# Kernel optimization log

Hardware: AMD Instinct MI355X
Metric: run time of the kernel (lower is better)

## Reference

```python
import math
import jax, jax.numpy as jnp
from jax import lax
import numpy as np


D_MODEL = 1024
BATCH = 4
SEQ = 8192
DEPTH = 1

MLSTM_HEADS = 4
MLSTM_WIDTH = D_MODEL
MLSTM_VDIM = MLSTM_WIDTH // MLSTM_HEADS
MLSTM_QKDIM = MLSTM_VDIM // 2
MLSTM_CONV = 4
MLSTM_CHUNK = 64
S5_WIDTH = D_MODEL // 2
S5_GROUP = 16
S5_GROUPS = S5_WIDTH // S5_GROUP
S5_STATE = 64
S5_DT_MIN = 1e-3
S5_DT_MAX = 1e-1
FFN_HIDDEN = ((8 * D_MODEL // 3 + 127) // 128) * 128
FFN_CONV = 3
ALPHA = (2.0 * DEPTH) ** 0.25
BETA = (8.0 * DEPTH) ** -0.25
LN_EPS = 1e-5
IN_SIZES = (MLSTM_WIDTH, MLSTM_WIDTH, MLSTM_HEADS, MLSTM_HEADS, S5_WIDTH, D_MODEL, D_MODEL)
IN_WIDTH = sum(IN_SIZES)
IN_SPLITS = tuple(int(s) for s in np.cumsum(IN_SIZES)[:-1])
F_OFF = 2 * MLSTM_WIDTH + MLSTM_HEADS


def _standardize(x):
    xf = x.astype(jnp.float32)
    mu = jnp.mean(xf, axis=-1, keepdims=True)
    var = jnp.mean(jnp.square(xf - mu), axis=-1, keepdims=True)
    return ((xf - mu) * lax.rsqrt(var + LN_EPS)).astype(x.dtype)


def _layer_norm(x, gain, bias):
    return _standardize(x) * gain + bias


def _causal_dwconv(x, w, b):
    K = w.shape[0]
    S = x.shape[1]
    xp = jnp.pad(x, ((0, 0), (K - 1, 0), (0, 0)))
    y = b
    for j in range(K):
        y = y + w[j] * xp[:, j:j + S]
    return y


def _mlstm_chunkwise(q, k, v, i_pre, f_pre):
    Bsz, H, S, dk = q.shape
    dv = v.shape[-1]
    L = MLSTM_CHUNK
    nc = S // L
    f32 = jnp.float32
    q = q.astype(f32) * (MLSTM_QKDIM ** -0.5)
    k = k.astype(f32)
    v = v.astype(f32)
    ig = i_pre.astype(f32)
    logf = jax.nn.log_sigmoid(f_pre.astype(f32))

    def to_chunks(a):
        return jnp.moveaxis(a.reshape((Bsz, H, nc, L) + a.shape[3:]), 2, 0)

    causal = jnp.tril(jnp.ones((L, L), dtype=bool))

    def step(carry, xs):
        C, n, m = carry
        qb, kb, vb, ib, fb = xs
        b = jnp.cumsum(fb, axis=-1)
        D = b[..., :, None] - b[..., None, :] + ib[..., None, :]
        D = jnp.where(causal, D, -jnp.inf)
        inter = b + m[..., None]
        m_t = jnp.maximum(inter, jnp.max(D, axis=-1))
        wmat = jnp.exp(D - m_t[..., None])
        sc_inter = jnp.exp(inter - m_t)
        s = jnp.einsum('bhtd,bhsd->bhts', qb, kb) * wmat
        num = jnp.einsum('bhts,bhsv->bhtv', s, vb) + sc_inter[..., None] * jnp.einsum('bhtd,bhdv->bhtv', qb, C)
        den = jnp.sum(s, axis=-1) + sc_inter * jnp.einsum('bhtd,bhd->bht', qb, n)
        h = num / jnp.maximum(jnp.abs(den), jnp.exp(-m_t))[..., None]
        b_last = b[..., -1]
        g = b_last[..., None] - b + ib
        m_new = jnp.maximum(b_last + m, jnp.max(g, axis=-1))
        wk = jnp.exp(g - m_new[..., None])
        decay = jnp.exp(b_last + m - m_new)
        kw = kb * wk[..., None]
        C_new = decay[..., None, None] * C + jnp.einsum('bhsd,bhsv->bhdv', kw, vb)
        n_new = decay[..., None] * n + jnp.sum(kw, axis=2)
        return (C_new, n_new, m_new), h

    init = (jnp.zeros((Bsz, H, dk, dv), f32), jnp.zeros((Bsz, H, dk), f32), jnp.zeros((Bsz, H), f32))
    _, hc = lax.scan(step, init, (to_chunks(q), to_chunks(k), to_chunks(v), to_chunks(ig), to_chunks(logf)))
    return jnp.moveaxis(hc, 0, 2).reshape(Bsz, H, S, dv)


def _s5_ssm(u, lam_re, lam_im, log_dt, b_re, b_im, c_re, c_im, d):
    Bsz, S, W = u.shape
    f32 = jnp.float32
    uf = u.astype(f32)
    lam_re = lam_re.astype(f32)
    lam_im = lam_im.astype(f32)
    dt = jnp.exp(log_dt.astype(f32))[:, None]
    mag = jnp.exp(lam_re * dt)
    ar = mag * jnp.cos(lam_im * dt)
    ai = mag * jnp.sin(lam_im * dt)
    den = lam_re * lam_re + lam_im * lam_im
    zr = ((ar - 1.0) * lam_re + ai * lam_im) / den
    zi = (ai * lam_re - (ar - 1.0) * lam_im) / den
    bbr = zr[..., None] * b_re - zi[..., None] * b_im
    bbi = zr[..., None] * b_im + zi[..., None] * b_re
    ug = uf.reshape(Bsz, S, S5_GROUPS, S5_GROUP)
    bu_r = jnp.einsum('bsgc,gpc->bsgp', ug, bbr)
    bu_i = jnp.einsum('bsgc,gpc->bsgp', ug, bbi)
    a_r = jnp.broadcast_to(ar, bu_r.shape)
    a_i = jnp.broadcast_to(ai, bu_r.shape)

    def combine(e1, e2):
        a1r, a1i, b1r, b1i = e1
        a2r, a2i, b2r, b2i = e2
        return (a1r * a2r - a1i * a2i,
                a1r * a2i + a1i * a2r,
                a2r * b1r - a2i * b1i + b2r,
                a2r * b1i + a2i * b1r + b2i)

    _, _, xr, xi = lax.associative_scan(combine, (a_r, a_i, bu_r, bu_i), axis=1)
    y = jnp.einsum('gcp,bsgp->bsgc', c_re, xr) - jnp.einsum('gcp,bsgp->bsgc', c_im, xi)
    y = y.reshape(Bsz, S, W) + d * uf
    return y.astype(u.dtype)


def _hybrid_mixer(h, w_in, b_in, w_mlstm_conv, b_mlstm_conv, w_mlstm_q, w_mlstm_k, mlstm_norm_gain,
                  w_mlstm_down, s5_lam_re, s5_lam_im, s5_log_dt, s5_b_re, s5_b_im, s5_c_re, s5_c_im,
                  s5_d, w_s5_glu, w_mix_out):
    Bsz, S, _ = h.shape
    proj = h @ w_in + b_in
    xm, om, ip, fp, us, ga, gb = jnp.split(proj, IN_SPLITS, axis=-1)
    xc = jax.nn.silu(_causal_dwconv(xm, w_mlstm_conv, b_mlstm_conv)).reshape(Bsz, S, MLSTM_HEADS, MLSTM_VDIM)
    q = jnp.einsum('bshc,hcd->bhsd', xc, w_mlstm_q)
    k = jnp.einsum('bshc,hcd->bhsd', xc, w_mlstm_k)
    v = xm.reshape(Bsz, S, MLSTM_HEADS, MLSTM_VDIM).transpose(0, 2, 1, 3)
    hm = _mlstm_chunkwise(q, k, v, ip.transpose(0, 2, 1), fp.transpose(0, 2, 1))
    hm = _standardize(hm).transpose(0, 2, 1, 3).reshape(Bsz, S, MLSTM_WIDTH).astype(h.dtype)
    y_a = (hm * mlstm_norm_gain * jax.nn.sigmoid(om)) @ w_mlstm_down
    ys = jax.nn.gelu(_s5_ssm(us, s5_lam_re, s5_lam_im, s5_log_dt, s5_b_re, s5_b_im, s5_c_re, s5_c_im, s5_d))
    val, gate = jnp.split(ys @ w_s5_glu, 2, axis=-1)
    y_b = val * jax.nn.sigmoid(gate)
    y = jax.nn.sigmoid(ga) * y_a + jax.nn.sigmoid(gb) * y_b
    return y @ w_mix_out


def _conv_glu_ffn(h, w_ffn_up, w_ffn_conv, b_ffn_conv, w_ffn_down):
    val, gate = jnp.split(h @ w_ffn_up, 2, axis=-1)
    gate = jax.nn.gelu(_causal_dwconv(gate, w_ffn_conv, b_ffn_conv))
    return (gate * val) @ w_ffn_down


def setup_inputs(seed: int = 0) -> dict:
    key = jax.random.key(seed)
    ks = iter(jax.random.split(key, 40))
    f32 = jnp.float32
    L = DEPTH

    def nrm(shape, scale):
        return scale * jax.random.normal(next(ks), shape, f32)

    x = nrm((BATCH, SEQ, D_MODEL), 1.0)
    c = nrm((BATCH, D_MODEL), 1.0)
    w_ada = nrm((L, D_MODEL, 6 * D_MODEL), 0.5 * D_MODEL ** -0.5)
    b_ada = nrm((L, 6 * D_MODEL), 0.02)
    w_in = nrm((L, D_MODEL, IN_WIDTH), D_MODEL ** -0.5)
    f_bias = jnp.linspace(3.0, 6.0, MLSTM_HEADS, dtype=f32)
    b_in = nrm((L, IN_WIDTH), 0.02).at[:, F_OFF:F_OFF + MLSTM_HEADS].add(f_bias)
    w_mlstm_conv = nrm((L, MLSTM_CONV, MLSTM_WIDTH), MLSTM_CONV ** -0.5)
    b_mlstm_conv = nrm((L, MLSTM_WIDTH), 0.02)
    w_mlstm_q = nrm((L, MLSTM_HEADS, MLSTM_VDIM, MLSTM_QKDIM), MLSTM_VDIM ** -0.5)
    w_mlstm_k = nrm((L, MLSTM_HEADS, MLSTM_VDIM, MLSTM_QKDIM), MLSTM_VDIM ** -0.5)
    mlstm_norm_gain = 1.0 + nrm((L, MLSTM_WIDTH), 0.02)
    w_mlstm_down = nrm((L, MLSTM_WIDTH, D_MODEL), MLSTM_WIDTH ** -0.5)
    s5_lam_re = -0.5 + nrm((L, S5_GROUPS, S5_STATE), 0.01)
    s5_lam_im = math.pi * jnp.arange(S5_STATE, dtype=f32) + nrm((L, S5_GROUPS, S5_STATE), 0.01)
    s5_log_dt = math.log(S5_DT_MIN) + jax.random.uniform(next(ks), (L, S5_GROUPS), f32) * (math.log(S5_DT_MAX) - math.log(S5_DT_MIN))
    s5_b_re = nrm((L, S5_GROUPS, S5_STATE, S5_GROUP), (2.0 * S5_GROUP) ** -0.5)
    s5_b_im = nrm((L, S5_GROUPS, S5_STATE, S5_GROUP), (2.0 * S5_GROUP) ** -0.5)
    s5_c_re = nrm((L, S5_GROUPS, S5_GROUP, S5_STATE), (2.0 * S5_STATE) ** -0.5)
    s5_c_im = nrm((L, S5_GROUPS, S5_GROUP, S5_STATE), (2.0 * S5_STATE) ** -0.5)
    s5_d = nrm((L, S5_WIDTH), 1.0)
    w_s5_glu = nrm((L, S5_WIDTH, 2 * D_MODEL), S5_WIDTH ** -0.5)
    w_mix_out = nrm((L, D_MODEL, D_MODEL), BETA * D_MODEL ** -0.5)
    ln1_gain = 1.0 + nrm((L, D_MODEL), 0.02)
    ln1_bias = nrm((L, D_MODEL), 0.02)
    w_ffn_up = nrm((L, D_MODEL, 2 * FFN_HIDDEN), D_MODEL ** -0.5)
    w_ffn_conv = nrm((L, FFN_CONV, FFN_HIDDEN), FFN_CONV ** -0.5)
    b_ffn_conv = nrm((L, FFN_HIDDEN), 0.02)
    w_ffn_down = nrm((L, FFN_HIDDEN, D_MODEL), BETA * FFN_HIDDEN ** -0.5)
    ln2_gain = 1.0 + nrm((L, D_MODEL), 0.02)
    ln2_bias = nrm((L, D_MODEL), 0.02)
    return {'x': x, 'c': c, 'w_ada': w_ada, 'b_ada': b_ada, 'w_in': w_in, 'b_in': b_in,
            'w_mlstm_conv': w_mlstm_conv, 'b_mlstm_conv': b_mlstm_conv, 'w_mlstm_q': w_mlstm_q,
            'w_mlstm_k': w_mlstm_k, 'mlstm_norm_gain': mlstm_norm_gain, 'w_mlstm_down': w_mlstm_down,
            's5_lam_re': s5_lam_re, 's5_lam_im': s5_lam_im, 's5_log_dt': s5_log_dt, 's5_b_re': s5_b_re,
            's5_b_im': s5_b_im, 's5_c_re': s5_c_re, 's5_c_im': s5_c_im, 's5_d': s5_d, 'w_s5_glu': w_s5_glu,
            'w_mix_out': w_mix_out, 'ln1_gain': ln1_gain, 'ln1_bias': ln1_bias, 'w_ffn_up': w_ffn_up,
            'w_ffn_conv': w_ffn_conv, 'b_ffn_conv': b_ffn_conv, 'w_ffn_down': w_ffn_down,
            'ln2_gain': ln2_gain, 'ln2_bias': ln2_bias}


def reference(x, c, w_ada, b_ada, w_in, b_in, w_mlstm_conv, b_mlstm_conv, w_mlstm_q, w_mlstm_k,
              mlstm_norm_gain, w_mlstm_down, s5_lam_re, s5_lam_im, s5_log_dt, s5_b_re, s5_b_im,
              s5_c_re, s5_c_im, s5_d, w_s5_glu, w_mix_out, ln1_gain, ln1_bias, w_ffn_up, w_ffn_conv,
              b_ffn_conv, w_ffn_down, ln2_gain, ln2_bias):
    c_act = jax.nn.silu(c)
    for l in range(DEPTH):
        mod = c_act @ w_ada[l] + b_ada[l]
        sh1, sc1, g1, sh2, sc2, g2 = [m[:, None, :] for m in jnp.split(mod, 6, axis=-1)]
        h = _standardize(x) * (1.0 + sc1) + sh1
        mix = _hybrid_mixer(h, w_in[l], b_in[l], w_mlstm_conv[l], b_mlstm_conv[l], w_mlstm_q[l],
                            w_mlstm_k[l], mlstm_norm_gain[l], w_mlstm_down[l], s5_lam_re[l],
                            s5_lam_im[l], s5_log_dt[l], s5_b_re[l], s5_b_im[l], s5_c_re[l],
                            s5_c_im[l], s5_d[l], w_s5_glu[l], w_mix_out[l])
        x = _layer_norm(ALPHA * x + (1.0 + g1) * mix, ln1_gain[l], ln1_bias[l])
        h = _standardize(x) * (1.0 + sc2) + sh2
# ... rest of the reference not shown
```

## Files before the change

kernel.hip:

```cpp
#include <hip/hip_runtime.h>
#include <hip/hip_cooperative_groups.h>
#include <cstdio>
#include <cstdint>
namespace cg = cooperative_groups;

#define DI __device__ __forceinline__
typedef unsigned short bf16_t;
typedef short bf16x8 __attribute__((ext_vector_type(8)));
typedef float f32x4 __attribute__((ext_vector_type(4)));

constexpr int T_ = 32768, S_ = 8192, FH = 2816;
constexpr size_t U_ = 67108864;
constexpr float ALPHA_ = 1.189207115002721f;

constexpr size_t OFF_WIN = 0;
constexpr size_t OFF_WQK = OFF_WIN + 9437184;
constexpr size_t OFF_WDN = OFF_WQK + 524288;
constexpr size_t OFF_WGL = OFF_WDN + 2097152;
constexpr size_t OFF_WMX = OFF_WGL + 2097152;
constexpr size_t OFF_WUP = OFF_WMX + 2097152;
constexpr size_t OFF_WFD = OFF_WUP + 11534336;
constexpr size_t OFF_MOD = OFF_WFD + 5767168;
constexpr size_t OFF_APOW = OFF_MOD + 98304;
constexpr size_t OFF_BBAR = OFF_APOW + 1064960;
// ... 399 lines not shown
                float4 sh = *(const float4*)(mb + c), sc = *(const float4*)(mb + 1024 + c);
                f32x4 o;
                o[0] = (vv[rr][4 * i] - mean) * rstd * (1.f + sc.x) + sh.x;
                o[1] = (vv[rr][4 * i + 1] - mean) * rstd * (1.f + sc.y) + sh.y;
                o[2] = (vv[rr][4 * i + 2] - mean) * rstd * (1.f + sc.z) + sh.z;
                o[3] = (vv[rr][4 * i + 3] - mean) * rstd * (1.f + sc.w) + sh.w;
                *(uint2*)(h1 + (size_t)row * 1024 + c) = pk4(o);
#pragma unroll
                for (int e = 0; e < 4; ++e) {
                    const float4 w0 = gw0[i * 4 + e], w1 = gw1[i * 4 + e];
                    ga[0] += o[e] * w0.x; ga[1] += o[e] * w0.y; ga[2] += o[e] * w0.z; ga[3] += o[e] * w0.w;
                    ga[4] += o[e] * w1.x; ga[5] += o[e] * w1.y; ga[6] += o[e] * w1.z; ga[7] += o[e] * w1.w;
                }
            }
#pragma unroll
            for (int j = 0; j < 8; ++j) ga[j] = wsum(ga[j]);
            if (lane < 8) {
                float val = ga[0];
#pragma unroll
                for (int j = 1; j < 8; ++j) val = (lane == j) ? ga[j] : val;
                val += p.in[5][2048 + lane];
                const int b = row >> 13, sidx = row & 8191;
                if (lane < 4) ig[(size_t)(b * 4 + lane) * 8192 + sidx] = val;
                else lf[(size_t)(b * 4 + lane - 4) * 8192 + sidx] = logsig(val);
            }
        }
    }
    const float2* apow = (const float2*)(ws + OFF_APOW);
    const float2* bbar = (const float2*)(ws + OFF_BBAR);
    const float* cre = p.in[17];
    const float* cim = p.in[18];
    const int gtid = blockIdx.x * 512 + fresh_tid(), gstr = gridDim.x * 512;
    bf16_t* emat = (bf16_t*)(ws + OFF_EMAT);
    for (int idx = gtid; idx < 32 * 128 * 128; idx += gstr) {
        const int g = idx >> 14, m = (idx >> 7) & 127, k8 = idx & 127;
        const int pp = m & 63, j = k8 >> 1, c20 = (k8 & 1) * 8;
        const float2 a = apow[(size_t)(g * 64 + pp) * 65 + (63 - j)];
        const float4* bp = (const float4*)(bbar + (size_t)(g * 64 + pp) * 16 + c20);
        float o[8];
#pragma unroll
        for (int e = 0; e < 4; ++e) {
            float4 b2 = bp[e];
            o[2 * e] = (m < 64) ? (a.x * b2.x - a.y * b2.y) : (a.x * b2.y + a.y * b2.x);
            o[2 * e + 1] = (m < 64) ? (a.x * b2.z - a.y * b2.w) : (a.x * b2.w + a.y * b2.z);
        }
        *(uint4*)(emat + (size_t)idx * 8) = make_uint4(pk2(o[0], o[1]), pk2(o[2], o[3]), pk2(o[4], o[5]), pk2(o[6], o[7]));
    }
}

struct EpiIn {
    const float* bin; bf16_t *xm, *xmT, *og, *sga, *sgb, *us;
    DI void operator()(const f32x4 (&acc)[2][2][4][2], const pg8::Unit& u, int wr, int wc, int fr, int fq) const {
        const int pn = u.pn;
        int boff, c0, slot;
        if (pn < 4) { boff = 0; c0 = 0; slot = 0; }
        else if (pn < 8) { boff = 1024; c0 = 1024; slot = 0; }
        else if (pn < 10) { boff = 2056; c0 = 2048; slot = 0; }
        else if (pn < 14) { boff = 2568; c0 = 2560; slot = 1; }
        else { boff = 3592; c0 = 3584; slot = 2; }
        const int colb = pn * 256 + wc * 32 + 8 * fq - c0;
        f32x4 bia[2][2];
#pragma unroll
        for (int bj = 0; bj < 2; ++bj) { bia[bj][0] = *(const f32x4*)(bin + boff + colb + bj * 128); bia[bj][1] = *(const f32x4*)(bin + boff + colb + bj * 128 + 4); }
        const int t0 = u.pm * 256 + wr * 64 + fr;
        if (pn < 4) {
#pragma unroll
            for (int i = 0; i < 16; ++i) {
                const int ai = TILE_AI(i), m = TILE_M(i), bj = TILE_BJ(i);
                const int t = t0 + ai * 128 + m * 16, col = colb + bj * 128;
                const f32x4 v0 = acc[ai][bj][m][0] + bia[bj][0], v1 = acc[ai][bj][m][1] + bia[bj][1];
                *(uint4*)(xm + (size_t)t * 1024 + col) = pk8(v0, v1);
                const int b = t >> 13, sidx = t & 8191;
                bf16_t* tp = xmT + ((((size_t)(b * 4 + (col >> 8)) * 128 + (sidx >> 6)) * 256 + (col & 255)) * 64) + (sidx & 63);
#pragma unroll
                for (int r = 0; r < 4; ++r) { *tp = f2bf(v0[r]); tp += 64; asm volatile("" : "+v"(tp)); }
#pragma unroll
                for (int r = 0; r < 4; ++r) { *tp = f2bf(v1[r]); tp += 64; asm volatile("" : "+v"(tp)); }
            }
        } else if (pn == 8 || pn == 9) {
#pragma unroll
            for (int i = 0; i < 16; ++i) {
                const int ai = TILE_AI(i), m = TILE_M(i), bj = TILE_BJ(i);
                const int t = t0 + ai * 128 + m * 16, col = colb + bj * 128;
                *(uint4*)(us + (size_t)t * 512 + col) = pk8(acc[ai][bj][m][0] + bia[bj][0], acc[ai][bj][m][1] + bia[bj][1]);
            }
        } else {
            unsigned char* dst = (unsigned char*)og + (size_t)slot * U_;
#pragma unroll
            for (int i = 0; i < 16; ++i) {
                const int ai = TILE_AI(i), m = TILE_M(i), bj = TILE_BJ(i);
                const int t = t0 + ai * 128 + m * 16, col = colb + bj * 128;
                f32x4 v0 = acc[ai][bj][m][0] + bia[bj][0], v1 = acc[ai][bj][m][1] + bia[bj][1];
#pragma unroll
                for (int r = 0; r < 4; ++r) { v0[r] = sigm(v0[r]); v1[r] = sigm(v1[r]); }
                *(uint2*)(dst + (size_t)t * 1024 + col) = make_uint2(pk4u8(v0), pk4u8(v1));
            }
        }
    }
};

DI void s5_tables_late(const Params& p, const int gtid, const int gstr) {
    unsigned char* ws = p.ws;
    const float2* apow = (const float2*)(ws + OFF_APOW);
    const float2* bbar = (const float2*)(ws + OFF_BBAR);
    const float* cre = p.in[17];
    const float* cim = p.in[18];
    bf16_t* kc = (bf16_t*)(ws + OFF_KC);
    for (int idx = gtid; idx < 32 * 64 * 16 * 2; idx += gstr) {
        const int g = idx >> 11, tau = (idx >> 5) & 63, c = (idx >> 1) & 15, c20 = (idx & 1) * 8;
        float sacc[8];
#pragma unroll
        for (int e = 0; e < 8; ++e) sacc[e] = 0.f;
#pragma unroll 4
        for (int pp = 0; pp < 64; ++pp) {
            const float cr = cre[(size_t)(g * 16 + c) * 64 + pp], ci = cim[(size_t)(g * 16 + c) * 64 + pp];
            const float2 a = apow[(size_t)(g * 64 + pp) * 65 + tau];
            const float wr_ = cr * a.x - ci * a.y, wi_ = cr * a.y + ci * a.x;
            const float4* bp = (const float4*)(bbar + (size_t)(g * 64 + pp) * 16 + c20);
#pragma unroll
            for (int e = 0; e < 4; ++e) { float4 b2 = bp[e]; sacc[2 * e] += wr_ * b2.x - wi_ * b2.y; sacc[2 * e + 1] += wr_ * b2.z - wi_ * b2.w; }
        }
        *(uint4*)(kc + (((size_t)(g * 64 + tau) * 16 + c) * 16 + c20)) = make_uint4(pk2(sacc[0], sacc[1]), pk2(sacc[2], sacc[3]), pk2(sacc[4], sacc[5]), pk2(sacc[6], sacc[7]));
    }
    bf16_t* cmat = (bf16_t*)(ws + OFF_CMAT);
    for (int idx = gtid; idx < 32 * 1024 * 16; idx += gstr) {
        const int g = idx >> 14, m = (idx >> 4) & 1023, kk0 = (idx & 15) * 8;
        const int t = m >> 4, c = m & 15, p0 = kk0 & 63;
        const float4* crp = (const float4*)(cre + (size_t)(g * 16 + c) * 64 + p0);
        const float4* cip = (const float4*)(cim + (size_t)(g * 16 + c) * 64 + p0);
        float4 cr0 = crp[0], cr1 = crp[1], ci0 = cip[0], ci1 = cip[1];
        const float crv[8] = {cr0.x, cr0.y, cr0.z, cr0.w, cr1.x, cr1.y, cr1.z, cr1.w};
        const float civ[8] = {ci0.x, ci0.y, ci0.z, ci0.w, ci1.x, ci1.y, ci1.z, ci1.w};
        float o[8];
#pragma unroll
        for (int e = 0; e < 8; ++e) {
            const float2 a = apow[(size_t)(g * 64 + p0 + e) * 65 + t + 1];
            o[e] = (kk0 < 64) ? (crv[e] * a.x - civ[e] * a.y) : -(crv[e] * a.y + civ[e] * a.x);
        }
        *(uint4*)(cmat + (size_t)idx * 8) = make_uint4(pk2(o[0], o[1]), pk2(o[2], o[3]), pk2(o[4], o[5]), pk2(o[6], o[7]));
    }
}

DI void phase3(const Params& p, unsigned char* smem, const int tid, const int vb, const int nvb) {
    unsigned char* ws = p.ws;
    const bf16_t* us = (const bf16_t*)(ws + 7 * U_);
    const bf16_t* emat = (const bf16_t*)(ws + OFF_EMAT);
    float* ebuf = (float*)((unsigned char*)p.out + (size_t)48 * 1048576);
    const bf16_t* xm = (const bf16_t*)(ws + 2 * U_);
    bf16_t* xc = (bf16_t*)(ws + 1 * U_);
    for (int it = vb; it < 256; it += nvb) {
        const int g = it >> 3, nt = (it >> 1) & 3, kh = it & 1;
        f32x4 acc[4][4];
        auto lb = [=](int r, int k) -> uint4 { return *(const uint4*)(us + ((size_t)((nt * 128 + r) * 64 + ((k + kh * 512) >> 4))) * 512 + g * 16 + (k & 15)); };
        gemm_tile(smem, tid, 8, RowMajor{emat + (size_t)g * 128 * 1024 + kh * 512, 1024}, lb, acc);
        epi_loop(acc, tid, [&](const int epi_f, const int epi_t, const f32x4 accv) __attribute__((always_inline)) {
            const int f = epi_f, n = nt * 128 + epi_t;
            *(f32x4*)(ebuf + (size_t)kh * 2097152 + ((size_t)n * 32 + g) * 128 + f) = accv;
        });
    }
    if (blockIdx.x >= 128) s5_tables_late(p, (blockIdx.x - 128) * 512 + fresh_tid(), (gridDim.x - 128) * 512);
    for (int i0 = vb; i0 < 512; i0 += nvb) {
        const int cgp = tid & 127, half = tid >> 7;
        const int t0 = i0 * 64 + half * 32, s0 = t0 & 8191;
        const int c0 = cgp * 8;
        float w[4][8], bb[8];
#pragma unroll
        for (int j = 0; j < 4; ++j)
#pragma unroll
            for (int e = 0; e < 8; ++e) w[j][e] = p.in[6][j * 1024 + c0 + e];
#pragma unroll
        for (int e = 0; e < 8; ++e) bb[e] = p.in[7][c0 + e];
        float r0[8], r1[8], r2[8];
#pragma unroll
        for (int e = 0; e < 8; ++e) { r0[e] = 0.f; r1[e] = 0.f; r2[e] = 0.f; }
        if (s0 > 0) {
            uint4 a = *(const uint4*)(xm + (size_t)(t0 - 3) * 1024 + c0), b = *(const uint4*)(xm + (size_t)(t0 - 2) * 1024 + c0), c = *(const uint4*)(xm + (size_t)(t0 - 1) * 1024 + c0);
            const unsigned* pa = (const unsigned*)&a; const unsigned* pb = (const unsigned*)&b; const unsigned* pc = (const unsigned*)&c;
#pragma unroll
            for (int e = 0; e < 4; ++e) {
                r0[2 * e] = bf2f(pa[e] & 0xffff); r0[2 * e + 1] = bf2f(pa[e] >> 16);
                r1[2 * e] = bf2f(pb[e] & 0xffff); r1[2 * e + 1] = bf2f(pb[e] >> 16);
                r2[2 * e] = bf2f(pc[e] & 0xffff); r2[2 * e + 1] = bf2f(pc[e] >> 16);
            }
        }
        for (int tb = 0; tb < 32; tb += 8) {
            uint4 av[8];
#pragma unroll
            for (int i = 0; i < 8; ++i) av[i] = *(const uint4*)(xm + (size_t)(t0 + tb + i) * 1024 + c0);
#pragma unroll
            for (int i = 0; i < 8; ++i) {
                const unsigned* pa = (const unsigned*)&av[i];
                float cur[8], y[8];
#pragma unroll
                for (int e = 0; e < 4; ++e) { cur[2 * e] = bf2f(pa[e] & 0xffff); cur[2 * e + 1] = bf2f(pa[e] >> 16); }
#pragma unroll
                for (int e = 0; e < 8; ++e) {
                    float z = bb[e] + w[0][e] * r0[e] + w[1][e] * r1[e] + w[2][e] * r2[e] + w[3][e] * cur[e];
                    y[e] = z * sigm(z);
                    r0[e] = r1[e]; r1[e] = r2[e]; r2[e] = cur[e];
                }
                *(uint4*)(xc + (size_t)(t0 + tb + i) * 1024 + c0) = make_uint4(pk2(y[0], y[1]), pk2(y[2], y[3]), pk2(y[4], y[5]), pk2(y[6], y[7]));
            }
        }
    }
    for (int u = vb * 4 + (tid >> 6); u < 2048; u += nvb * 4) {
        const int lane = tid & 63;
        const int bh = u >> 7, c = u & 127;
        const size_t o = (size_t)bh * 8192 + c * 64 + lane;
        float b = ((const float*)(ws + OFF_LOGF))[o];
        float ii = ((const float*)(ws + OFF_IG))[o];
        for (int d = 1; d < 64; d <<= 1) { float t = __shfl_up(b, d, 64); if (lane >= d) b += t; }
        float bl = __shfl(b, 63, 64);
        float g = bl - b + ii;
        for (int o2 = 32; o2 > 0; o2 >>= 1) g = fmaxf(g, __shfl_xor(g, o2, 64));
        ((float*)(ws + OFF_BCUM))[o] = b;
        if (lane == 0) { ((float*)(ws + OFF_AARR))[u] = g; ((float*)(ws + OFF_BLAST))[u] = bl; }
    }
}

DI void phase4_small(const Params& p, unsigned char* smem) {
    unsigned char* ws = p.ws;
    const int tid = fresh_tid();
    const int lane = tid & 63, wid = tid >> 6;
    if (blockIdx.x >= gridDim.x - 2) {
        const int bh = (blockIdx.x - (gridDim.x - 2)) * 8 + wid;
        const float* aa = (const float*)(ws + OFF_AARR) + bh * 128;
        const float* bl = (const float*)(ws + OFF_BLAST) + bh * 128;
        float* ms = (float*)(ws + OFF_MST) + bh * 132;
        const float p0 = bl[2 * lane], q0 = aa[2 * lane], p1 = bl[2 * lane + 1], q1 = aa[2 * lane + 1];
        float P = p0 + p1, Q = fmaxf(q0 + p1, q1);
#pragma unroll
        for (int d = 1; d < 64; d <<= 1) {
            const float Pp = __shfl_up(P, d, 64), Qp = __shfl_up(Q, d, 64);
            if (lane >= d) { Q = fmaxf(Qp + P, Q); P = Pp + P; }
        }
        float Pe = __shfl_up(P, 1, 64), Qe = __shfl_up(Q, 1, 64);
// ... 83 lines not shown
        }
    if (tid < 64) {
        const size_t o = (size_t)bh * 8192 + c * 64 + tid;
        float bl = ((const float*)(ws + OFF_BLAST))[u];
        float mn = ((const float*)(ws + OFF_MST))[bh * 132 + c + 1];
        wk[tid] = __expf(bl - ((const float*)(ws + OFF_BCUM))[o] + ((const float*)(ws + OFF_IG))[o] - mn);
    }
    __syncthreads();
    {
        const int d = tid >> 1, hf = tid & 1;
        const bf16_t* kr = kT + (((size_t)bh * 128 + c) * 128 + d) * 64 + hf * 32;
        float s = 0.f;
#pragma unroll
        for (int i = 0; i < 4; ++i) {
            uint4 a = *(const uint4*)(kr + i * 8);
            const unsigned* pa = (const unsigned*)&a;
#pragma unroll
            for (int e = 0; e < 4; ++e) { s += bf2f(pa[e] & 0xffff) * wk[hf * 32 + i * 8 + 2 * e] + bf2f(pa[e] >> 16) * wk[hf * 32 + i * 8 + 2 * e + 1]; }
        }
        s += __shfl_xor(s, 1, 64);
        if (hf == 0) ((float*)(ws + OFF_NU))[((size_t)bh * 128 + c) * 128 + d] = s;
    }
    bf16x8 af[2][2];
#pragma unroll
    for (int mi = 0; mi < 2; ++mi)
#pragma unroll
        for (int ks = 0; ks < 2; ++ks) {
            const int j0 = ks * 32 + (lane >> 4) * 8;
            uint4 a = *(const uint4*)(kT + (((size_t)bh * 128 + c) * 128 + 32 * w + 16 * mi + (lane & 15)) * 64 + j0);
            const unsigned* pa = (const unsigned*)&a;
            uint4 o;
            unsigned* po = (unsigned*)&o;
#pragma unroll
            for (int e = 0; e < 4; ++e) po[e] = pk2(bf2f(pa[e] & 0xffff) * wk[j0 + 2 * e], bf2f(pa[e] >> 16) * wk[j0 + 2 * e + 1]);
            af[mi][ks] = __builtin_bit_cast(bf16x8, o);
        }
#pragma unroll
    for (int nh = 0; nh < 2; ++nh) {
        f32x4 acc[2][8];
#pragma unroll
        for (int mi = 0; mi < 2; ++mi)
#pragma unroll
            for (int ni = 0; ni < 8; ++ni) acc[mi][ni] = f32x4{0.f, 0.f, 0.f, 0.f};
#pragma unroll
        for (int ni = 0; ni < 8; ++ni)
#pragma unroll
            for (int ks = 0; ks < 2; ++ks)
#pragma unroll
                for (int mi = 0; mi < 2; ++mi) acc[mi][ni] = mfma16(af[mi][ks], vfr[nh][ni][ks], acc[mi][ni]);
#pragma unroll
        for (int mi = 0; mi < 2; ++mi)
#pragma unroll
            for (int ni = 0; ni < 8; ++ni) {
                const int dv = nh * 128 + ni * 16 + (lane & 15), d = 32 * w + 16 * mi + (lane >> 4) * 4;
                *(uint2*)(UT + (((size_t)bh * 128 + c) * 256 + dv) * 128 + d) = pk4(acc[mi][ni]);
            }
    }
    __syncthreads();
}

DI void phase5(const Params& p, unsigned char* smem, const int tid, const int vb, const int nvb) {
    unsigned char* ws = p.ws;
    const bf16_t* us = (const bf16_t*)(ws + 7 * U_);
    const bf16_t* kc = (const bf16_t*)(ws + OFF_KC);
    const bf16_t* cmat = (const bf16_t*)(ws + OFF_CMAT);
    const bf16_t* xcar = (const bf16_t*)((unsigned char*)p.out + (size_t)40 * 1048576);
    bf16_t* ys = (bf16_t*)p.out;
    const float* dsk = p.in[19];
    for (int it = vb; it < 1024; it += nvb) {
        const int g = it >> 5, mt = (it < 512) ? (7 - ((it >> 2) & 7)) : ((it >> 2) & 7), nt = it & 3;
        const int ktz = 128 * (mt + 1);
        const int nk = 2 * (mt + 1) + 2;
        auto la = [=](int r, int kv) -> uint4 {
            const int m = mt * 128 + r;
            if (kv < ktz) {
                const int t = m >> 4, c = m & 15, j = kv >> 4, c0 = kv & 15;
                if (j > t) return make_uint4(0, 0, 0, 0);
                return *(const uint4*)(kc + (((size_t)(g * 64 + (t - j)) * 16 + c) * 16 + c0));
            }
            return *(const uint4*)(cmat + ((size_t)(g * 1024 + m)) * 128 + (kv - ktz));
        };
        auto lb = [=](int r, int kv) -> uint4 {
            const int n = nt * 128 + r;
            if (kv < ktz) return *(const uint4*)(us + ((size_t)(n * 64 + (kv >> 4))) * 512 + g * 16 + (kv & 15));
            return *(const uint4*)(xcar + ((size_t)n * 32 + g) * 128 + (kv - ktz));
        };
        f32x4 acc[4][4];
        gemm_tile(smem, tid, nk, la, lb, acc);
        epi_loop(acc, tid, [&](const int epi_f, const int epi_t, const f32x4 accv) __attribute__((always_inline)) {
            const int m = mt * 128 + epi_f, n = nt * 128 + epi_t;
            const int t = m >> 4, c = m & 15;
            const size_t tok = (size_t)n * 64 + t;
            const int ch = g * 16 + c;
            uint2 uu = *(const uint2*)(us + tok * 512 + ch);
            float4 dd = *(const float4*)(dsk + ch);
            f32x4 v = accv;
            v[0] = gelu_t(v[0] + dd.x * bf2f(uu.x & 0xffff));
            v[1] = gelu_t(v[1] + dd.y * bf2f(uu.x >> 16));
            v[2] = gelu_t(v[2] + dd.z * bf2f(uu.y & 0xffff));
            v[3] = gelu_t(v[3] + dd.w * bf2f(uu.y >> 16));
            *(uint2*)(ys + tok * 512 + ch) = pk4(v);
        });
    }
    for (int u = vb; u < 2048; u += nvb) mlstm_u_unit(p, smem, tid, u);
}

DI void phase6_scan(const Params& p, unsigned char* smem) {
    unsigned char* ws = p.ws;
    const int tid = fresh_tid();
    for (int it = blockIdx.x; it < 256; it += gridDim.x) {
        const int e4 = it * 512 + tid;
        const int bh = e4 >> 13;
        const size_t off = (size_t)(e4 & 8191) * 4;
        bf16_t* base = (bf16_t*)(ws + 1 * U_) + (size_t)bh * 128 * 32768 + off;
        const float* bl = (const float*)(ws + OFF_BLAST) + bh * 128;
        const float* ms = (const float*)(ws + OFF_MST) + bh * 132;
        float C[4] = {0.f, 0.f, 0.f, 0.f};
        uint2 nxt[16];
#pragma unroll
        for (int i = 0; i < 16; ++i) nxt[i] = *(const uint2*)(base + (size_t)i * 32768);
        for (int c8 = 0; c8 < 128; c8 += 16) {
            float decv[16];
#pragma unroll
            for (int i = 0; i < 16; ++i) decv[i] = __expf(bl[c8 + i] + ms[c8 + i] - ms[c8 + i + 1]);
#pragma unroll
            for (int i = 0; i < 16; ++i) {
                const int c = c8 + i;
                uint2 v = nxt[i];
                if (c + 16 < 128) nxt[i] = *(const uint2*)(base + (size_t)(c + 16) * 32768);
                *(uint2*)(base + (size_t)c * 32768) = make_uint2(pk2(C[0], C[1]), pk2(C[2], C[3]));
                const float dec = decv[i];
                C[0] = dec * C[0] + bf2f(v.x & 0xffff); C[1] = dec * C[1] + bf2f(v.x >> 16);
                C[2] = dec * C[2] + bf2f(v.y & 0xffff); C[3] = dec * C[3] + bf2f(v.y >> 16);
            }
        }
    }
    if (blockIdx.x < 32) {
        const int bh = blockIdx.x >> 1, d = (blockIdx.x & 1) * 64 + (tid & 63), seg = tid >> 6;
        float* nb = (float*)(ws + OFF_NU) + (size_t)bh * 128 * 128 + d;
        const float* bl = (const float*)(ws + OFF_BLAST) + bh * 128;
        const float* ms = (const float*)(ws + OFF_MST) + bh * 132;
        float2* L = (float2*)smem;
        float vv[16], dd[16];
#pragma unroll
        for (int i = 0; i < 16; ++i) { const int c = seg * 16 + i; vv[i] = nb[c * 128]; dd[i] = __expf(bl[c] + ms[c] - ms[c + 1]); }
        float n = 0.f, D = 1.f;
#pragma unroll
        for (int i = 0; i < 16; ++i) { n = dd[i] * n + vv[i]; D *= dd[i]; }
        L[seg * 64 + (tid & 63)] = make_float2(n, D);
        __syncthreads();
        n = 0.f;
        for (int s2 = 0; s2 < seg; ++s2) { const float2 l = L[s2 * 64 + (tid & 63)]; n = l.y * n + l.x; }
#pragma unroll
        for (int i = 0; i < 16; ++i) { const int c = seg * 16 + i; nb[c * 128] = n; n = dd[i] * n + vv[i]; }
        __syncthreads();
    }
}
struct EpiGlu {
    bf16_t* yb;
    DI void operator()(const f32x4 (&acc)[2][2][4][2], const pg8::Unit& u, int wr, int wc, int fr, int fq) const {
        pg8::epi8(acc, u, wr, wc, fr, fq, [&](int t, int col8, f32x4 v0, f32x4 v1) __attribute__((always_inline)) {
            f32x4 o;
#pragma unroll
            for (int r = 0; r < 4; ++r) o[r] = v0[r] * sigm(v1[r]);
            *(uint2*)(yb + (size_t)t * 1024 + (col8 >> 1)) = pk4(o);
        });
    }
};

DI void mlstm_out_unit(const Params& p, unsigned char* smem, const int tid, int u) {
    unsigned char* ws = p.ws;
    const int lane = tid & 63, w = tid >> 6;
    const int bh = u >> 7, c = u & 127, b = bh >> 2, h = bh & 3;
    float* gk = (float*)smem;
    float* bq = gk + 64;
    float* sci = bq + 64;
    float* emt = sci + 64;
    float* qn = emt + 64;
    float* rden = qn + 64;
    float* part = rden + 64;
    float* mean_s = part + 256;
    float* rstd_s = mean_s + 64;
    uint4* xs = (uint4*)(smem + 4096);
    const bf16_t* q = (const bf16_t*)((unsigned char*)p.out + U_);
    const bf16_t* k = q + (size_t)16 * 8192 * 128;
    const bf16_t* vT = (const bf16_t*)(ws + 3 * U_);
    const bf16_t* CT = (const bf16_t*)(ws + 1 * U_);
    const bf16_t* og = (const bf16_t*)(ws + 4 * U_);
    bf16_t* hm = (bf16_t*)p.out;
    const float mc = ((const float*)(ws + OFF_MST))[bh * 132 + c];
    const size_t tok0 = (size_t)bh * 8192 + c * 64;
    bf16x8 ctf[4][4];
    {
        const bf16_t* ctb0 = CT + (((size_t)bh * 128 + c) * 256 + 64 * w + (lane & 15)) * 128 + (lane >> 4) * 8;
#pragma unroll
        for (int ks = 0; ks < 4; ++ks)
#pragma unroll
            for (int i = 0; i < 4; ++i) ctf[ks][i] = ld16(ctb0 + (size_t)i * 16 * 128 + ks * 32);
    }
    if (w == 0) {
        float bj = ((const float*)(ws + OFF_BCUM))[tok0 + lane], ij = ((const float*)(ws + OFF_IG))[tok0 + lane];
        float g = ij - bj, pm = g;
        for (int d = 1; d < 64; d <<= 1) { float o = __shfl_up(pm, d, 64); if (lane >= d) pm = fmaxf(pm, o); }
        float mt = bj + fmaxf(mc, pm);
        gk[lane] = g; bq[lane] = bj - mt; sci[lane] = __expf(bj + mc - mt); emt[lane] = __expf(-mt);
    }
    {
        const int t = tid >> 2, p4 = tid & 3;
        const bf16_t* qr = q + (tok0 + t) * 128 + p4 * 32;
        const float* nr = (const float*)(ws + OFF_NU) + ((size_t)bh * 128 + c) * 128 + p4 * 32;
        float s = 0.f;
#pragma unroll
        for (int i = 0; i < 4; ++i) {
            uint4 a = *(const uint4*)(qr + i * 8);
            const unsigned* pa = (const unsigned*)&a;
#pragma unroll
            for (int e = 0; e < 4; ++e) s += bf2f(pa[e] & 0xffff) * nr[i * 8 + 2 * e] + bf2f(pa[e] >> 16) * nr[i * 8 + 2 * e + 1];
        }
        s += __shfl_xor(s, 1, 64); s += __shfl_xor(s, 2, 64);
        if (p4 == 0) qn[t] = s;
    }
    __syncthreads();
    {
        f32x4 X[4];
#pragma unroll
        for (int jt = 0; jt < 4; ++jt) X[jt] = f32x4{0.f, 0.f, 0.f, 0.f};
        const bf16_t* qb = q + (tok0 + 16 * w + (lane & 15)) * 128 + (lane >> 4) * 8;
        bf16x8 qf[4];
#pragma unroll
        for (int ks = 0; ks < 4; ++ks) qf[ks] = ld16(qb + ks * 32);
#pragma unroll
        for (int jt = 0; jt < 4; ++jt) {
            if (jt <= w) {
                const bf16_t* kb = k + (tok0 + 16 * jt + (lane & 15)) * 128 + (lane >> 4) * 8;
#pragma unroll
                for (int ks = 0; ks < 4; ++ks) X[jt] = mfma16(ld16(kb + ks * 32), qf[ks], X[jt]);
            }
        }
// ... 363 lines not shown
DI void xcd_barrier_complete(unsigned* bar, unsigned x, unsigned& nloc, unsigned& nx) {
    const unsigned G = gridDim.x;
    unsigned sum, cnt, mine, sp = 0u;
    for (;;) {
        sum = 0u; cnt = 0u; mine = 0u;
#pragma unroll
        for (unsigned j = 0; j < 16; ++j) { const unsigned c = xb_ld(&bar[XB_XCNT(j)]); sum += c; cnt += (c > 0u) ? 1u : 0u; mine = (j == x) ? c : mine; }
        if (sum == G) break;
        __builtin_amdgcn_s_sleep(1);
        if ((++sp & 255u) == 0u) { if (xb_ld(&bar[XB_TMO])) break; if (sp > XB_SPIN_CAP) { atomicAdd(&bar[XB_TMO], 1u); break; } }
    }
    nloc = mine > 0u ? mine : 1u; nx = cnt > 0u ? cnt : 1u;
}
DI void xcd_barrier(unsigned* bar, volatile __attribute__((address_space(3))) unsigned* st) {
    asm volatile("s_waitcnt vmcnt(0)" ::: "memory");
    __syncthreads();
    if (fresh_tid() == 0) {
        __builtin_amdgcn_s_waitcnt(0);
        const unsigned x = xb_xcc_id();
        unsigned nloc = st[0], nx = st[1];
        if (nloc == 0u) { xcd_barrier_complete(bar, x, nloc, nx); st[0] = nloc; st[1] = nx; }
        const unsigned old = xb_add(&bar[XB_XSUB(x)], 1u);
        const unsigned gen = old / nloc;
        if (old + 1u == (gen + 1u) * nloc) {
            __builtin_amdgcn_fence(__ATOMIC_RELEASE, "agent");
            asm volatile("s_waitcnt vmcnt(0)" ::: "memory");
            const unsigned og = xb_add(&bar[XB_TOP], 1u);
            const unsigned tg = og / nx;
            if (og + 1u == (tg + 1u) * nx) xb_add(&bar[XB_TOPGEN], 1u);
            else XB_SPIN(xb_ld(&bar[XB_TOPGEN]) == tg, bar);
            __builtin_amdgcn_fence(__ATOMIC_ACQUIRE, "agent");
            xb_add(&bar[XB_XGEN(x)], 1u);
            asm volatile("s_waitcnt vmcnt(0)" ::: "memory");
        } else {
            XB_SPIN(xb_ld(&bar[XB_XGEN(x)]) == gen, bar);
            __builtin_amdgcn_fence(__ATOMIC_ACQUIRE, "agent");
            asm volatile("s_waitcnt vmcnt(0)" ::: "memory");
        }
    }
    __syncthreads();
}

constexpr int LDS_BYTES = 131072;
__global__ void __launch_bounds__(512, 2) fwd_megakernel(Params p) {
    extern __shared__ __attribute__((aligned(16))) unsigned char lds[];
    cg::grid_group grid = cg::this_grid();
    unsigned* bar = (unsigned*)(p.ws + OFF_BAR);
    __shared__ __attribute__((aligned(16))) unsigned xb_st[4];
    volatile __attribute__((address_space(3))) unsigned* st = (volatile __attribute__((address_space(3))) unsigned*)xb_st;
    if (threadIdx.x < 4) xb_st[threadIdx.x] = 0u;
    __syncthreads();
    if (threadIdx.x == 0) (void)xb_add(&bar[XB_XCNT(xb_xcc_id())], 1u);
#define GSYNC() xcd_barrier(bar, st)
#define HALF_CTX int ft_ = threadIdx.x; asm volatile("" : "+v"(ft_)); const int half = ft_ >> 8, vtid = ft_ & 255; \
    const int vb = blockIdx.x * 2 + half, nvb = gridDim.x * 2; unsigned char* hsm = lds + half * 65536;
    PG8_LAS unsigned char* glds = (PG8_LAS unsigned char*)lds;
    unsigned char* ws = p.ws;
    pg8::StaticOrder S;
    if (p.out == nullptr) grid.sync();
    { HALF_CTX phase0(p, hsm, vtid, vb, nvb); }
    GSYNC();
    phase1(p, lds);
    GSYNC();
    {
        pg8::Gemm g{(const bf16_t*)(ws + 1 * U_), (const bf16_t*)(ws + OFF_WIN), 1024, 1024, 1024, 0};
        S.init(T_, 4608, gridDim.x, blockIdx.x);
        EpiIn E{p.in[5], (bf16_t*)(ws + 2 * U_), (bf16_t*)(ws + 3 * U_), (bf16_t*)(ws + 4 * U_), (bf16_t*)(ws + 5 * U_), (bf16_t*)(ws + 6 * U_), (bf16_t*)(ws + 7 * U_)};
        pg8::gemm_phase(glds, g, S, E);
    }
    GSYNC();
    { HALF_CTX phase3(p, hsm, vtid, vb, nvb); }
    GSYNC();
    phase4_small(p, lds);
    {
        bf16_t* q = (bf16_t*)((unsigned char*)p.out + U_);
        pg8::Gemm g{(const bf16_t*)(ws + 1 * U_), (const bf16_t*)(ws + OFF_WQK), 1024, 256, 256, 512};
        S.init(T_, 1024, gridDim.x, blockIdx.x);
        EpiQK E{q, q + (size_t)16 * 8192 * 128, (bf16_t*)(ws + 7 * U_ + U_ / 2)};
        pg8::gemm_phase(glds, g, S, E);
    }
    GSYNC();
    { HALF_CTX phase5(p, hsm, vtid, vb, nvb); }
    GSYNC();
    phase6_scan(p, lds);
    {
        pg8::Gemm g{(const bf16_t*)p.out, (const bf16_t*)(ws + OFF_WGL), 512, 512, 512, 0};
        S.init(T_, 2048, gridDim.x, blockIdx.x);
        EpiGlu E{(bf16_t*)(ws + 7 * U_)};
        pg8::gemm_phase(glds, g, S, E);
    }
    GSYNC();
    { HALF_CTX for (int u = vb; u < 2048; u += nvb) mlstm_out_unit(p, hsm, vtid, u); }
    GSYNC();
    {
        pg8::Gemm g{(const bf16_t*)p.out, (const bf16_t*)(ws + OFF_WDN), 1024, 1024, 1024, 0};
        S.init(T_, 1024, gridDim.x, blockIdx.x);
        EpiDown E{(const unsigned char*)(ws + 5 * U_), (const unsigned char*)(ws + 6 * U_), (const bf16_t*)(ws + 7 * U_), (bf16_t*)(ws + 1 * U_)};
        pg8::gemm_phase(glds, g, S, E);
    }
    GSYNC();
    {
        pg8::Gemm g{(const bf16_t*)(ws + 1 * U_), (const bf16_t*)(ws + OFF_WMX), 1024, 1024, 1024, 0};
        S.init(T_, 1024, gridDim.x, blockIdx.x);
        EpiRes E{p.in[0], (const float*)(ws + OFF_MOD) + 2048, (bf16_t*)(ws + 2 * U_)};
        pg8::gemm_phase(glds, g, S, E);
    }
    GSYNC();
    phase10(p);
    GSYNC();
    {
        pg8::Gemm g{(const bf16_t*)(ws + 1 * U_), (const bf16_t*)(ws + OFF_WUP), 1024, 1024, 1024, 0};
        S.init(T_, 5632, gridDim.x, blockIdx.x);
        EpiUpF E{(bf16_t*)(ws + 4 * U_), p.in[25], p.in[26], p.out, p.out + HALO_ELEMS, p.out + 2 * HALO_ELEMS};
        pg8::gemm_phase(glds, g, S, E);
    }
    GSYNC();
    phase12(p);
    GSYNC();
    {
        pg8::Gemm g{(const bf16_t*)(ws + 4 * U_), (const bf16_t*)(ws + OFF_WFD), FH, FH, FH, 0};
        S.init(T_, 1024, gridDim.x, blockIdx.x);
        EpiRes2 E{(const bf16_t*)(ws + 2 * U_), (const float2*)(ws + OFF_STATS), p.in[22], p.in[23], (const float*)(ws + OFF_MOD) + 5120, (bf16_t*)(ws + 1 * U_)};
        pg8::gemm_phase(glds, g, S, E);
    }
    GSYNC();
    phase14(p);
}

extern "C" void kernel_launch(void* const* d_in, const int* in_sizes, int n_in, void* d_out, int out_size, void* d_ws, size_t ws_size, hipStream_t stream) {
    static int grid_blocks = 0;
    if (grid_blocks == 0) {
        if (n_in != 30 || out_size != T_ * 1024 || ws_size < 8 * U_) { fprintf(stderr, "kernel_launch: unexpected shapes (n_in %d out %d ws %zu)\n", n_in, out_size, ws_size); grid_blocks = -1; return; }
        int dev = 0, cus = 0, per_cu = 0;
        (void)hipGetDevice(&dev);
        (void)hipDeviceGetAttribute(&cus, hipDeviceAttributeMultiprocessorCount, dev);
        if (hipFuncSetAttribute((const void*)fwd_megakernel, hipFuncAttributeMaxDynamicSharedMemorySize, LDS_BYTES) != hipSuccess) { fprintf(stderr, "hipFuncSetAttribute failed\n"); grid_blocks = -1; return; }
        (void)hipOccupancyMaxActiveBlocksPerMultiprocessor(&per_cu, fwd_megakernel, 512, LDS_BYTES);
        if (per_cu < 1) { fprintf(stderr, "occupancy query says 0 blocks/CU\n"); per_cu = 1; }
        grid_blocks = cus;
    }
    if (grid_blocks < 0) return;
    Params p{};
    for (int i = 0; i < 30; ++i) p.in[i] = (const float*)d_in[i];
    p.out = (float*)d_out;
    p.ws = (unsigned char*)d_ws;
    if (hipMemsetAsync((unsigned char*)d_ws + OFF_BAR, 0, 16384, stream) != hipSuccess) { fprintf(stderr, "memset failed\n"); return; }
    void* args[] = {&p};
    hipError_t e = hipLaunchCooperativeKernel((const void*)fwd_megakernel, dim3(grid_blocks), dim3(512), args, LDS_BYTES, stream);
    if (e != hipSuccess) fprintf(stderr, "cooperative launch failed: %s (grid %d)\n", hipGetErrorString(e), grid_blocks);
}
```

Measured before the change: 1.737 ms.

## Store S5 input in group-major blocked layout and serialize normalizer scan on tail blocks

The S5 input projection output `us` is now written in a group-major blocked layout, so each 16-channel group's tokens are contiguous. The phase-3 and phase-5 GEMM B-loads then read contiguous 16-byte rows instead of strided 1024-byte hops, and the gelu epilogue uses the same layout. The normalizer prefix scan in phase6 moves from 32 blocks doing a two-level LDS scan to the last 4 blocks doing a plain sequential scan per thread. This removes the LDS use and barriers and frees the low-index blocks, but it lengthens the serial chain on those 4 blocks.

```diff
diff --git a/kernel.hip b/kernel.hip
--- a/kernel.hip
+++ b/kernel.hip
@@ -505,7 +505,7 @@
             for (int i = 0; i < 16; ++i) {
                 const int ai = TILE_AI(i), m = TILE_M(i), bj = TILE_BJ(i);
                 const int t = t0 + ai * 128 + m * 16, col = colb + bj * 128;
-                *(uint4*)(us + (size_t)t * 512 + col) = pk8(acc[ai][bj][m][0] + bia[bj][0], acc[ai][bj][m][1] + bia[bj][1]);
+                *(uint4*)(us + ((((size_t)(col >> 4) * 512 + (t >> 6)) * 64 + (t & 63)) * 16 + (col & 15))) = pk8(acc[ai][bj][m][0] + bia[bj][0], acc[ai][bj][m][1] + bia[bj][1]);
             }
         } else {
             unsigned char* dst = (unsigned char*)og + (size_t)slot * U_;
@@ -574,7 +574,7 @@
     for (int it = vb; it < 256; it += nvb) {
         const int g = it >> 3, nt = (it >> 1) & 3, kh = it & 1;
         f32x4 acc[4][4];
-        auto lb = [=](int r, int k) -> uint4 { return *(const uint4*)(us + ((size_t)((nt * 128 + r) * 64 + ((k + kh * 512) >> 4))) * 512 + g * 16 + (k & 15)); };
+        auto lb = [=](int r, int k) -> uint4 { return *(const uint4*)(us + ((size_t)g * 512 + nt * 128 + r) * 1024 + kh * 512 + k); };
         gemm_tile(smem, tid, 8, RowMajor{emat + (size_t)g * 128 * 1024 + kh * 512, 1024}, lb, acc);
         epi_loop(acc, tid, [&](const int epi_f, const int epi_t, const f32x4 accv) __attribute__((always_inline)) {
             const int f = epi_f, n = nt * 128 + epi_t;
@@ -824,7 +824,7 @@
         };
         auto lb = [=](int r, int kv) -> uint4 {
             const int n = nt * 128 + r;
-            if (kv < ktz) return *(const uint4*)(us + ((size_t)(n * 64 + (kv >> 4))) * 512 + g * 16 + (kv & 15));
+            if (kv < ktz) return *(const uint4*)(us + ((size_t)g * 512 + n) * 1024 + kv);
             return *(const uint4*)(xcar + ((size_t)n * 32 + g) * 128 + (kv - ktz));
         };
         f32x4 acc[4][4];
@@ -834,7 +834,7 @@
             const int t = m >> 4, c = m & 15;
             const size_t tok = (size_t)n * 64 + t;
             const int ch = g * 16 + c;
-            uint2 uu = *(const uint2*)(us + tok * 512 + ch);
+            uint2 uu = *(const uint2*)(us + (((size_t)g * 512 + n) * 64 + t) * 16 + c);
             float4 dd = *(const float4*)(dsk + ch);
             f32x4 v = accv;
             v[0] = gelu_t(v[0] + dd.x * bf2f(uu.x & 0xffff));
@@ -847,7 +847,7 @@
     for (int u = vb; u < 2048; u += nvb) mlstm_u_unit(p, smem, tid, u);
 }
 
-DI void phase6_scan(const Params& p, unsigned char* smem) {
+DI void phase6_scan(const Params& p) {
     unsigned char* ws = p.ws;
     const int tid = fresh_tid();
     for (int it = blockIdx.x; it < 256; it += gridDim.x) {
@@ -877,25 +877,20 @@
             }
         }
     }
-    if (blockIdx.x < 32) {
-        const int bh = blockIdx.x >> 1, d = (blockIdx.x & 1) * 64 + (tid & 63), seg = tid >> 6;
+    if (blockIdx.x >= gridDim.x - 4) {
+        const int e = (blockIdx.x - (gridDim.x - 4)) * 512 + tid;
+        const int bh = e >> 7, d = e & 127;
         float* nb = (float*)(ws + OFF_NU) + (size_t)bh * 128 * 128 + d;
         const float* bl = (const float*)(ws + OFF_BLAST) + bh * 128;
         const float* ms = (const float*)(ws + OFF_MST) + bh * 132;
-        float2* L = (float2*)smem;
-        float vv[16], dd[16];
-#pragma unroll
-        for (int i = 0; i < 16; ++i) { const int c = seg * 16 + i; vv[i] = nb[c * 128]; dd[i] = __expf(bl[c] + ms[c] - ms[c + 1]); }
-        float n = 0.f, D = 1.f;
-#pragma unroll
-        for (int i = 0; i < 16; ++i) { n = dd[i] * n + vv[i]; D *= dd[i]; }
-        L[seg * 64 + (tid & 63)] = make_float2(n, D);
-        __syncthreads();
-        n = 0.f;
-        for (int s2 = 0; s2 < seg; ++s2) { const float2 l = L[s2 * 64 + (tid & 63)]; n = l.y * n + l.x; }
-#pragma unroll
-        for (int i = 0; i < 16; ++i) { const int c = seg * 16 + i; nb[c * 128] = n; n = dd[i] * n + vv[i]; }
-        __syncthreads();
+        float n = 0.f;
+        for (int c0 = 0; c0 < 128; c0 += 16) {
+            float vv[16], dd[16];
+#pragma unroll
+            for (int i = 0; i < 16; ++i) { vv[i] = nb[(c0 + i) * 128]; dd[i] = __expf(bl[c0 + i] + ms[c0 + i] - ms[c0 + i + 1]); }
+#pragma unroll
+            for (int i = 0; i < 16; ++i) { nb[(c0 + i) * 128] = n; n = dd[i] * n + vv[i]; }
+        }
     }
 }
 struct EpiGlu {
@@ -1425,7 +1420,7 @@
     GSYNC();
     { HALF_CTX phase5(p, hsm, vtid, vb, nvb); }
     GSYNC();
-    phase6_scan(p, lds);
+    phase6_scan(p);
     {
         pg8::Gemm g{(const bf16_t*)p.out, (const bf16_t*)(ws + OFF_WGL), 512, 512, 512, 0};
         S.init(T_, 2048, gridDim.x, blockIdx.x);
```

New measurement: 1.705 ms. Within noise of the previous version (-1.8%).
